# Kernel optimization log

Measured on AMD Instinct MI355X. Metric: run time of the kernel, lower is better.

The kernel has to match this reference:

```python
"""Hybrid decoder trunk: 2 layers over a meta-token-prefixed sequence.

Inputs:
  x                : (BATCH, SEQ, D_MODEL) residual stream
  meta             : (N_META, D_MODEL) learned meta tokens, prepended before layer 0
  norm_mix_g       : (DEPTH, D_MODEL) pre-RMSNorm gains before each token mixer
  norm_mlp_g       : (DEPTH, D_MODEL) pre-RMSNorm gains before each channel mixer
  even_*           : params of even layers (retention + conformer conv head groups)
  odd_*            : params of odd layers (stick-breaking attention)
  mlp_w1, mlp_w2   : (DEPTH, D_MODEL, D_FF), (DEPTH, D_FF, D_MODEL) squared-ReLU MLP
Output: (BATCH, SEQ, D_MODEL) residual stream with meta positions dropped.
"""
import jax, jax.numpy as jnp
from jax import lax

D_MODEL = 1024
BATCH = 8
SEQ = 4096
DEPTH = 2

N_META = 16
CHUNK = 128
PAD_FRONT = (-N_META) % CHUNK
RET_HEADS = 4
RET_QK_DIM = D_MODEL // 8
RET_V_DIM = 2 * RET_QK_DIM
RET_QK_W = RET_HEADS * RET_QK_DIM
RET_V_W = RET_HEADS * RET_V_DIM
CONV_CH = D_MODEL
CONV_WIDTH = 31
MIX_IN_EVEN = 2 * RET_QK_W + 2 * RET_V_W + 2 * CONV_CH
MIX_OUT_EVEN = RET_V_W + CONV_CH
RET_DECAY_OFFSET = 5.0
ROPE_BASE = 10000.0
SB_HEADS = 16
SB_HEAD_DIM = D_MODEL // SB_HEADS
D_FF = 4 * D_MODEL
EPS = 1e-6
N_EVEN = (DEPTH + 1) // 2
N_ODD = DEPTH // 2


def rmsnorm(x, g):
    xf = x.astype(jnp.float32)
    y = xf * lax.rsqrt(jnp.mean(xf * xf, axis=-1, keepdims=True) + EPS) * g.astype(jnp.float32)
    return y.astype(x.dtype)


def layernorm(x, g, b):
    xf = x.astype(jnp.float32)
    mu = jnp.mean(xf, axis=-1, keepdims=True)
    var = jnp.mean(jnp.square(xf - mu), axis=-1, keepdims=True)
    y = (xf - mu) * lax.rsqrt(var + EPS) * g.astype(jnp.float32) + b.astype(jnp.float32)
    return y.astype(x.dtype)


def rotary(x):
    P, d = x.shape[1], x.shape[-1]
    half = d // 2
    inv_freq = ROPE_BASE ** (-jnp.arange(half, dtype=jnp.float32) / half)
    ang = jnp.arange(P, dtype=jnp.float32)[:, None] * inv_freq[None, :]
    cos = jnp.cos(ang)[None, :, None, :]
    sin = jnp.sin(ang)[None, :, None, :]
    x1, x2 = x[..., :half], x[..., half:]
    return jnp.concatenate([x1 * cos - x2 * sin, x1 * sin + x2 * cos], axis=-1)


def retention_chunkwise(q, k, v):
    b, P, H, dk = q.shape
    dv = v.shape[-1]
    n = P // CHUNK
    log_g = jnp.log1p(-jnp.exp2(-RET_DECAY_OFFSET - jnp.arange(H, dtype=jnp.float32)))
    idx = jnp.arange(CHUNK, dtype=jnp.float32)
    diff = idx[:, None] - idx[None, :]
    inner_decay = jnp.where(diff[None] >= 0, jnp.exp(jnp.maximum(diff, 0.0)[None] * log_g[:, None, None]), 0.0)
    qc = q.reshape(b, n, CHUNK, H, dk)
    kc = k.reshape(b, n, CHUNK, H, dk)
    vc = v.reshape(b, n, CHUNK, H, dv)
    scores = jnp.einsum('bnihd,bnjhd->bnhij', qc, kc) * inner_decay
    o_inner = jnp.einsum('bnhij,bnjhe->bnihe', scores, vc)
    k_dec = kc * jnp.exp((CHUNK - 1 - idx)[:, None] * log_g[None, :])[:, :, None]
    kv = jnp.einsum('bnjhd,bnjhe->nbhde', k_dec, vc)
    chunk_decay = jnp.exp(CHUNK * log_g)[None, :, None, None]

    def step(state, kv_n):
        return chunk_decay * state + kv_n, state

    _, prev = lax.scan(step, jnp.zeros((b, H, dk, dv), jnp.float32), kv)
    q_dec = qc * jnp.exp((idx + 1.0)[:, None] * log_g[None, :])[:, :, None]
    o_cross = jnp.einsum('bnihd,nbhde->bnihe', q_dec, prev)
    return (o_inner + o_cross).reshape(b, P, H, dv)


def head_groupnorm(o, g):
    mu = jnp.mean(o, axis=-1, keepdims=True)
    var = jnp.mean(jnp.square(o - mu), axis=-1, keepdims=True)
    return (o - mu) * lax.rsqrt(var + EPS) * g.astype(jnp.float32)


def conformer_conv(u, conv_w, conv_b, ln_g, ln_b):
    a, gate = jnp.split(u, 2, axis=-1)
    hdn = a * jax.nn.sigmoid(gate)
    y = lax.conv_general_dilated(
        hdn, conv_w[:, None, :].astype(hdn.dtype), window_strides=(1,),
        padding=[(CONV_WIDTH - 1, 0)], dimension_numbers=('NWC', 'WIO', 'NWC'),
        feature_group_count=CONV_CH)
    y = y + conv_b.astype(y.dtype)
    return jax.nn.silu(layernorm(y, ln_g, ln_b))


def even_mixer(h, w_in, gn_g, conv_w, conv_b, ln_g, ln_b, w_out):
    b, L, _ = h.shape
    proj = h @ w_in.astype(h.dtype)
    q, k, v, g, u = jnp.split(proj, [RET_QK_W, 2 * RET_QK_W, 2 * RET_QK_W + RET_V_W,
                                     2 * RET_QK_W + 2 * RET_V_W], axis=-1)
    pad = ((0, 0), (PAD_FRONT, 0), (0, 0), (0, 0))
    q = jnp.pad(q.astype(jnp.float32).reshape(b, L, RET_HEADS, RET_QK_DIM), pad)
    k = jnp.pad(k.astype(jnp.float32).reshape(b, L, RET_HEADS, RET_QK_DIM), pad)
    v = jnp.pad(v.astype(jnp.float32).reshape(b, L, RET_HEADS, RET_V_DIM), pad)
    q = rotary(q)
    k = rotary(k) * (RET_QK_DIM ** -0.5)
    o = retention_chunkwise(q, k, v)[:, PAD_FRONT:]
    o = head_groupnorm(o, gn_g).reshape(b, L, RET_V_W).astype(h.dtype)
    o = jax.nn.silu(g) * o
    c = conformer_conv(u, conv_w, conv_b, ln_g, ln_b)
    return jnp.concatenate([o, c], axis=-1) @ w_out.astype(h.dtype)


def stick_breaking(q, k, v, n_pad):
    b, H, P, d = q.shape
    n = P // CHUNK
    scale = d ** -0.5
    key_pos = jnp.arange(P)

    def block(i):
        qb = lax.dynamic_slice_in_dim(q, i * CHUNK, CHUNK, axis=2)
        z = jnp.einsum('bhqd,bhkd->bhqk', qb, k) * scale
        q_pos = i * CHUNK + jnp.arange(CHUNK)
        valid = (key_pos[None, :] < q_pos[:, None]) & (key_pos[None, :] >= n_pad)
        log_keep = jnp.where(valid, jax.nn.log_sigmoid(-z), 0.0)
        after = lax.cumsum(log_keep, axis=3, reverse=True) - log_keep
        w = jnp.where(valid, jnp.exp(jax.nn.log_sigmoid(z) + after), 0.0)
        return jnp.einsum('bhqk,bhkd->bhqd', w, v)

    out = lax.map(block, jnp.arange(n))
    return jnp.transpose(out, (1, 0, 3, 2, 4)).reshape(b, P, H, d)


def odd_mixer(h, w_qkv, qn_g, kn_g, w_o):
    b, L, _ = h.shape
    qkv = h @ w_qkv.astype(h.dtype)
    q, k, v = jnp.split(qkv, 3, axis=-1)
    q = rmsnorm(q.reshape(b, L, SB_HEADS, SB_HEAD_DIM), qn_g)
    k = rmsnorm(k.reshape(b, L, SB_HEADS, SB_HEAD_DIM), kn_g)
    v = v.reshape(b, L, SB_HEADS, SB_HEAD_DIM)
    pad = ((0, 0), (PAD_FRONT, 0), (0, 0), (0, 0))
    to_bhpd = lambda t: jnp.transpose(jnp.pad(t.astype(jnp.float32), pad), (0, 2, 1, 3))
    o = stick_breaking(to_bhpd(q), to_bhpd(k), to_bhpd(v), PAD_FRONT)[:, PAD_FRONT:]
    o = o.reshape(b, L, D_MODEL).astype(h.dtype)
    return o @ w_o.astype(h.dtype)


def sq_relu_mlp(h, w1, w2):
    return jnp.square(jax.nn.relu(h @ w1.astype(h.dtype))) @ w2.astype(h.dtype)


def setup_inputs(seed: int = 0) -> dict:
    key = jax.random.key(seed)
    ks = jax.random.split(key, 17)
    nrm = lambda kk, shape, s: jax.random.normal(kk, shape, jnp.float32) * s
    return {
        "x": nrm(ks[0], (BATCH, SEQ, D_MODEL), 1.0),
        "meta": nrm(ks[1], (N_META, D_MODEL), 1.0),
        "norm_mix_g": 1.0 + nrm(ks[2], (DEPTH, D_MODEL), 0.02),
        "norm_mlp_g": 1.0 + nrm(ks[3], (DEPTH, D_MODEL), 0.02),
        "even_w_in": nrm(ks[4], (N_EVEN, D_MODEL, MIX_IN_EVEN), D_MODEL ** -0.5),
        "even_ret_gn_g": 1.0 + nrm(ks[5], (N_EVEN, RET_HEADS, RET_V_DIM), 0.02),
        "even_conv_w": nrm(ks[6], (N_EVEN, CONV_WIDTH, CONV_CH), CONV_WIDTH ** -0.5),
        "even_conv_b": nrm(ks[7], (N_EVEN, CONV_CH), 0.01),
        "even_conv_ln_g": 1.0 + nrm(ks[8], (N_EVEN, CONV_CH), 0.02),
        "even_conv_ln_b": nrm(ks[9], (N_EVEN, CONV_CH), 0.01),
        "even_w_out": nrm(ks[10], (N_EVEN, MIX_OUT_EVEN, D_MODEL), MIX_OUT_EVEN ** -0.5),
        "odd_w_qkv": nrm(ks[11], (N_ODD, D_MODEL, 3 * D_MODEL), D_MODEL ** -0.5),
        "odd_q_norm_g": 1.0 + nrm(ks[12], (N_ODD, SB_HEAD_DIM), 0.02),
        "odd_k_norm_g": 1.0 + nrm(ks[13], (N_ODD, SB_HEAD_DIM), 0.02),
        "odd_w_o": nrm(ks[14], (N_ODD, D_MODEL, D_MODEL), D_MODEL ** -0.5),
        "mlp_w1": nrm(ks[15], (DEPTH, D_MODEL, D_FF), D_MODEL ** -0.5),
        "mlp_w2": nrm(ks[16], (DEPTH, D_FF, D_MODEL), D_FF ** -0.5),
    }


def reference(x, meta, norm_mix_g, norm_mlp_g, even_w_in, even_ret_gn_g, even_conv_w,
              even_conv_b, even_conv_ln_g, even_conv_ln_b, even_w_out, odd_w_qkv,
              odd_q_norm_g, odd_k_norm_g, odd_w_o, mlp_w1, mlp_w2):
    b = x.shape[0]
    meta_b = jnp.broadcast_to(meta[None].astype(x.dtype), (b, N_META, D_MODEL))
    h = jnp.concatenate([meta_b, x], axis=1)
    for layer in range(DEPTH):
        j = layer // 2
        hn = rmsnorm(h, norm_mix_g[layer])
        if layer % 2 == 0:
            mix = even_mixer(hn, even_w_in[j], even_ret_gn_g[j], even_conv_w[j], even_conv_b[j],
                             even_conv_ln_g[j], even_conv_ln_b[j], even_w_out[j])
        else:
            mix = odd_mixer(hn, odd_w_qkv[j], odd_q_norm_g[j], odd_k_norm_g[j], odd_w_o[j])
        h = h + mix
        h = h + sq_relu_mlp(rmsnorm(h, norm_mlp_g[layer]), mlp_w1[layer], mlp_w2[layer])
    return h[:, N_META:]
```

## Files before the change

### kernel.hip

```cpp
#include <hip/hip_runtime.h>
#include <hip/hip_cooperative_groups.h>
#include <cstdio>
#include <cstdint>
namespace cg = cooperative_groups;
__host__ __device__ __forceinline__ int rowbase(int pm) { return (pm >> 4) * 4224 + 128 + (pm & 15) * 256; }
namespace pg8 {
#define PG8_LAS __attribute__((address_space(3)))
typedef unsigned short bf16_t;
typedef short bf16x8 __attribute__((ext_vector_type(8)));
typedef float f32x4 __attribute__((ext_vector_type(4)));
typedef unsigned u32x4 __attribute__((ext_vector_type(4)));
constexpr int BM = 256, BK = 64, HALF = 128, HTB = HALF * BK * 2  , STAGE_BYTES = 8 * HTB, NXCD = 8, WGM = 8;

__host__ __device__ __forceinline__ int lds_byte(int r, int c) { const int st = (r >> 4) * 2 + (c >> 5), rr = r & 15, cc = c & 31, ob = rr * 64 + cc * 2; return st * 1024 + (ob ^ (((ob >> 9) & 1) << 5)); }
__host__ __device__ __forceinline__ void stage_rc(int b, int& R, int& C) { const int st = b / 1024, sb = b % 1024, swz = sb ^ (((sb >> 9) & 1) << 5); R = (st >> 1) * 16 + swz / 64; C = (st & 1) * 32 + (swz % 64) / 2; }
__host__ __device__ __forceinline__ int perm32(int rho) { const int n = rho >> 4, i = rho & 15; return 8 * (i >> 2) + 4 * n + (i & 3); }

struct Unit { int pm, pn; };
struct Gemm { const bf16_t* A; const bf16_t* Bt; int M, N, K; };

struct StaticOrder {
    int nM, nN, nwg, G, c;
    __host__ __device__ void init(int M, int N, int G_, int c_) { nM = M / BM; nN = N / BM; nwg = nM * nN; G = G_; c = c_; }
    __host__ __device__ bool next(int i, Unit& u) const {
        const long L = (long)i * G + c; if (L >= nwg) return false;
        int wgid = (int)L; { const int q = nwg / NXCD, r = nwg % NXCD, xcd = wgid % NXCD, off = wgid / NXCD; wgid = (xcd < r ? xcd * (q + 1) : r * (q + 1) + (xcd - r) * q) + off; }
        const int nig = WGM * nN, gid = wgid / nig, fm = gid * WGM, gsz = (nM - fm) < WGM ? (nM - fm) : WGM;
        u.pm = fm + ((wgid % nig) % gsz); u.pn = (wgid % nig) / gsz; return true;
    }
    __device__ __forceinline__ void a_ready(const Unit&) const {}
    __device__ __forceinline__ void done(const Unit&) const {}
};

template <class Epi, class Sched, bool ALIGN_EPI = false, bool SP2 = false>
__device__ __forceinline__ void gemm_phase(PG8_LAS unsigned char* lds, const Gemm g, const Sched& S, const Epi& E) {
    int tid_l = threadIdx.x; asm volatile("" : "+v"(tid_l));
    const int tid = tid_l, wid = __builtin_amdgcn_readfirstlane(tid >> 6), lane = tid & 63, wr = wid >> 2, wc = wid & 3, fr = lane & 15, fq = lane >> 4;
    const int K = g.K, nt = K / BK;
    unsigned voffA[2], voffB[2];
#pragma unroll
    for (int i = 0; i < 2; ++i) { int R, C; stage_rc(tid * 16 + i * 8192, R, C); const int Rb = Epi::PERM ? ((R & ~31) + perm32(R & 31)) : R;
        voffA[i] = (unsigned)(R * K + C) * 2u; voffB[i] = (unsigned)(Rb * K + C) * 2u; }
    const size_t kstep = (size_t)(BK * 2);
    const size_t hstep = (size_t)HALF * K * 2;
    const size_t tstep = 2 * hstep;
    const unsigned ldsw = (unsigned)wid * 1024u;
    const int aoff = lds_byte(wr * 64 + fr, fq * 8), boff = lds_byte(wc * 32 + fr, fq * 8);
#define PG8_SA(b, h) (((b) * 2 + (h)) * HTB)
#define PG8_SB(b, h) ((4 + (b) * 2 + (h)) * HTB)
#define PG8_STAGE(bufoff, gbase, voff) do { _Pragma("unroll") for (int _i = 0; _i < 2; ++_i) \
        __builtin_amdgcn_global_load_lds((const unsigned*)((const char*)(gbase) + (voff)[_i]), (PG8_LAS unsigned*)(lds + (bufoff) + ldsw + _i * 8192), 16, 0, 0); } while (0)
#define PG8_LDA(dst, b, h) do { _Pragma("unroll") for (int m = 0; m < 4; ++m) _Pragma("unroll") for (int k = 0; k < 2; ++k) dst[m][k] = *(const PG8_LAS bf16x8*)(lds + PG8_SA(b, h) + aoff + m * 2048 + k * 1024); } while (0)
#define PG8_LDB(dst, b, h) do { _Pragma("unroll") for (int n = 0; n < 2; ++n) _Pragma("unroll") for (int k = 0; k < 2; ++k) dst[n][k] = *(const PG8_LAS bf16x8*)(lds + PG8_SB(b, h) + boff + n * 2048 + k * 1024); } while (0)
#define PG8_MMA(ai, bj, At, Bt) do { __builtin_amdgcn_s_setprio(1); _Pragma("unroll") for (int m = 0; m < 4; ++m) _Pragma("unroll") for (int n = 0; n < 2; ++n) _Pragma("unroll") for (int k = 0; k < 2; ++k) \
        acc[ai][bj][m][n] = __builtin_amdgcn_mfma_f32_16x16x32_bf16(Bt[n][k], At[m][k], acc[ai][bj][m][n], 0, 0, 0); __builtin_amdgcn_s_setprio(0); } while (0)
#define PG8_WAIT_V(n) asm volatile("s_waitcnt vmcnt(" #n ")" ::: "memory")
#define PG8_WAIT_L(n) asm volatile("s_waitcnt lgkmcnt(" #n ")" ::: "memory")
#define PG8_BAR __builtin_amdgcn_s_barrier()
#define PG8_SCHED __builtin_amdgcn_sched_barrier(0)
    Unit cur, nxt; int ui = 0;
    if (!S.next(0, cur)) return;
    f32x4 acc[2][2][4][2];
#pragma unroll
    for (int a = 0; a < 2; ++a)
#pragma unroll
        for (int b = 0; b < 2; ++b)
#pragma unroll
            for (int m = 0; m < 4; ++m)
#pragma unroll
                for (int n = 0; n < 2; ++n) acc[a][b][m][n] = (f32x4){0.f, 0.f, 0.f, 0.f};
    bf16x8 At[4][2], B0[2][2], B1[2][2];
    const char* cA = (const char*)g.A + (size_t)rowbase(cur.pm) * (size_t)(K * 2); const char* cB = (const char*)g.Bt + (size_t)cur.pn * tstep;
    S.a_ready(cur);
    if constexpr (SP2) {
        PG8_STAGE(PG8_SB(0, 0), cB, voffB); PG8_STAGE(PG8_SB(0, 1), cB + hstep, voffB); PG8_STAGE(PG8_SA(0, 0), cA, voffA); PG8_STAGE(PG8_SA(0, 1), cA + hstep, voffA);
        if (wr == 1) PG8_BAR;
        PG8_WAIT_V(2); PG8_BAR;
        PG8_STAGE(PG8_SB(1, 0), cB + kstep, voffB); PG8_STAGE(PG8_SA(1, 0), cA + kstep, voffA); PG8_STAGE(PG8_SB(1, 1), cB + hstep + kstep, voffB);
        PG8_WAIT_V(6); PG8_BAR;
    } else {
        PG8_STAGE(PG8_SB(0, 0), cB, voffB); PG8_STAGE(PG8_SA(0, 0), cA, voffA); PG8_STAGE(PG8_SB(0, 1), cB + hstep, voffB); PG8_STAGE(PG8_SA(0, 1), cA + hstep, voffA);
        if (wr == 1) PG8_BAR;
        PG8_WAIT_V(4); PG8_BAR;
        PG8_STAGE(PG8_SB(1, 0), cB + kstep, voffB); PG8_STAGE(PG8_SA(1, 0), cA + kstep, voffA); PG8_STAGE(PG8_SB(1, 1), cB + hstep + kstep, voffB);
        PG8_WAIT_V(6); PG8_BAR;
    }
    for (;;) {
        const bool has_next = S.next(ui + 1, nxt);
        const char* nA = has_next ? (const char*)g.A + (size_t)rowbase(nxt.pm) * (size_t)(K * 2) : cA; const char* nB = has_next ? (const char*)g.Bt + (size_t)nxt.pn * tstep : cB;
        for (int t = 0; t < nt; t += 2) {
            const bool last = (t == nt - 2);
            const char* a1 = cA + (size_t)(t + 1) * kstep;
            const char* a2 = last ? nA : cA + (size_t)(t + 2) * kstep; const char* b2 = last ? nB : cB + (size_t)(t + 2) * kstep;
            const char* a3 = a2 + kstep; const char* b3 = b2 + kstep;
            if (last && has_next) S.a_ready(nxt);
            if constexpr (SP2) {
            PG8_LDB(B0, 0, 0); PG8_LDB(B1, 0, 1); PG8_SCHED; PG8_LDA(At, 0, 0); PG8_STAGE(PG8_SA(1, 1), a1 + hstep, voffA);
            PG8_WAIT_V(8); PG8_WAIT_L(0); PG8_BAR; PG8_MMA(0, 0, At, B0); PG8_MMA(0, 1, At, B1); PG8_BAR; PG8_SCHED;
            PG8_LDA(At, 0, 1); PG8_STAGE(PG8_SB(0, 0), b2, voffB); PG8_STAGE(PG8_SB(0, 1), b2 + hstep, voffB); PG8_STAGE(PG8_SA(0, 0), a2, voffA);
            PG8_WAIT_V(8); PG8_WAIT_L(0); PG8_BAR; PG8_MMA(1, 0, At, B0); PG8_MMA(1, 1, At, B1); PG8_BAR; PG8_SCHED;
            PG8_LDB(B0, 1, 0); PG8_LDB(B1, 1, 1); PG8_SCHED; PG8_LDA(At, 1, 0); PG8_STAGE(PG8_SA(0, 1), a2 + hstep, voffA);
            PG8_WAIT_V(8); PG8_WAIT_L(0); PG8_BAR; PG8_MMA(0, 0, At, B0); PG8_MMA(0, 1, At, B1); PG8_BAR; PG8_SCHED;
            PG8_LDA(At, 1, 1); PG8_STAGE(PG8_SB(1, 0), b3, voffB); PG8_STAGE(PG8_SB(1, 1), b3 + hstep, voffB); PG8_STAGE(PG8_SA(1, 0), a3, voffA);
            PG8_WAIT_V(8); PG8_WAIT_L(0); PG8_BAR; PG8_MMA(1, 0, At, B0); PG8_MMA(1, 1, At, B1); PG8_BAR; PG8_SCHED;
            } else {
            PG8_LDB(B0, 0, 0); PG8_SCHED; PG8_LDA(At, 0, 0); PG8_STAGE(PG8_SA(1, 1), a1 + hstep, voffA);
            PG8_WAIT_L(8); PG8_BAR; PG8_WAIT_L(0); PG8_MMA(0, 0, At, B0); PG8_BAR; PG8_SCHED;
            PG8_LDB(B1, 0, 1); PG8_STAGE(PG8_SB(0, 0), b2, voffB);
            PG8_BAR; PG8_WAIT_L(0); PG8_MMA(0, 1, At, B1); PG8_BAR;
            PG8_LDA(At, 0, 1); PG8_STAGE(PG8_SA(0, 0), a2, voffA);
            PG8_BAR; PG8_WAIT_L(0); PG8_MMA(1, 0, At, B0); PG8_BAR; PG8_SCHED;
            PG8_STAGE(PG8_SB(0, 1), b2 + hstep, voffB);
            PG8_WAIT_V(6); PG8_BAR; PG8_MMA(1, 1, At, B1); PG8_BAR;
            PG8_LDB(B0, 1, 0); PG8_SCHED; PG8_LDA(At, 1, 0); PG8_STAGE(PG8_SA(0, 1), a2 + hstep, voffA);
            PG8_WAIT_L(8); PG8_BAR; PG8_WAIT_L(0); PG8_MMA(0, 0, At, B0); PG8_BAR; PG8_SCHED;
            PG8_LDB(B1, 1, 1); PG8_STAGE(PG8_SB(1, 0), b3, voffB);
            PG8_BAR; PG8_WAIT_L(0); PG8_MMA(0, 1, At, B1); PG8_BAR;
            PG8_LDA(At, 1, 1); PG8_STAGE(PG8_SA(1, 0), a3, voffA);
            PG8_BAR; PG8_WAIT_L(0); PG8_MMA(1, 0, At, B0); PG8_BAR; PG8_SCHED;
            PG8_STAGE(PG8_SB(1, 1), b3 + hstep, voffB);
            PG8_WAIT_V(6); PG8_BAR; PG8_MMA(1, 1, At, B1); PG8_BAR;
            }
// ... 153 lines not shown
                        *(u32x4*)(qk + (size_t)row * 1024 + 256 * pn + 128 * bj + 32 * wc + 8 * fq) = w;
                    }
                } else if (pn < 8) {
#pragma unroll
                    for (int bj = 0; bj < 2; ++bj) {
                        const f32x4 a = acc[ai][bj][m][0] * rs, b = acc[ai][bj][m][1] * rs;
                        u32x4 w; w.x = pk2(a[0], a[1]); w.y = pk2(a[2], a[3]); w.z = pk2(b[0], b[1]); w.w = pk2(b[2], b[3]);
                        *(u32x4*)(v + (size_t)row * 1024 + 256 * (pn - 4) + 128 * bj + 32 * wc + 8 * fq) = w;
                    }
                } else if (pn < 12) {
#pragma unroll
                    for (int bj = 0; bj < 2; ++bj) {
                        f32x4 a = acc[ai][bj][m][0] * rs, b = acc[ai][bj][m][1] * rs;
#pragma unroll
                        for (int i = 0; i < 4; ++i) { a[i] = a[i] * sigmoidf_(a[i]); b[i] = b[i] * sigmoidf_(b[i]); }
                        u32x4 w; w.x = pk2(a[0], a[1]); w.y = pk2(a[2], a[3]); w.z = pk2(b[0], b[1]); w.w = pk2(b[2], b[3]);
                        *(u32x4*)(gs + (size_t)row * 1024 + 256 * (pn - 8) + 128 * bj + 32 * wc + 8 * fq) = w;
                    }
                } else {
#pragma unroll
                    for (int bj = 0; bj < 2; ++bj) {
                        const f32x4 a = acc[ai][bj][m][0] * rs, g = acc[ai][bj][m][1] * rs;
                        float o[4];
#pragma unroll
                        for (int i = 0; i < 4; ++i) o[i] = a[i] * sigmoidf_(g[i]);
                        u32x2 w; w.x = pk2(o[0], o[1]); w.y = pk2(o[2], o[3]);
                        *(u32x2*)(hdn + (size_t)row * 1024 + 128 * (pn - 12) + 64 * bj + 16 * wc + 4 * fq) = w;
                    }
                }
            }
    }
};

template <bool BASE_F32, bool OUT_F32>
struct EpiRes {
    static constexpr bool PERM = true, AFTER_DRAIN = false;
    const float* bx; float* ox; bf16_t* hb; float* ssp;
    __device__ __forceinline__ void operator()(const AccT& acc, const pg8::Unit& u, int wr, int wc, int fr, int fq) const {
        const int col0 = u.pn * 256 + wc * 32 + 8 * fq, rb = rowbase(u.pm);
        if (BASE_F32) {
#pragma unroll
            for (int ai = 0; ai < 2; ++ai) {
                f32x4 base[4][2][2];
#pragma unroll
                for (int m = 0; m < 4; ++m) { const size_t off = (size_t)(u.pm * 256 + ai * 128 + wr * 64 + m * 16 + fr) * DM;
#pragma unroll
                    for (int bj = 0; bj < 2; ++bj) { base[m][bj][0] = *(const f32x4*)(bx + off + col0 + 128 * bj); base[m][bj][1] = *(const f32x4*)(bx + off + col0 + 128 * bj + 4); } }
#pragma unroll
                for (int m = 0; m < 4; ++m) {
                    const int row = rb + ai * 128 + wr * 64 + m * 16 + fr;
                    float ss = 0.f;
#pragma unroll
                    for (int bj = 0; bj < 2; ++bj) {
                        const f32x4 h0 = base[m][bj][0] + acc[ai][bj][m][0], h1 = base[m][bj][1] + acc[ai][bj][m][1];
                        ss += (h0[0] * h0[0] + h0[1] * h0[1]) + (h0[2] * h0[2] + h0[3] * h0[3]) + (h1[0] * h1[0] + h1[1] * h1[1]) + (h1[2] * h1[2] + h1[3] * h1[3]);
                        u32x4 w; w.x = pk2(h0[0], h0[1]); w.y = pk2(h0[2], h0[3]); w.z = pk2(h1[0], h1[1]); w.w = pk2(h1[2], h1[3]);
                        *(u32x4*)(hb + (size_t)row * 1024 + col0 + 128 * bj) = w;
                    }
                    ss += __shfl_xor(ss, 16); ss += __shfl_xor(ss, 32);
                    if (fq == 0) ssp[(size_t)row * 16 + u.pn * 4 + wc] = ss;
                }
            }
        } else {
            u32x4 base[2][4][2];
#pragma unroll
            for (int ai = 0; ai < 2; ++ai)
#pragma unroll
                for (int m = 0; m < 4; ++m) { const int row = rb + ai * 128 + wr * 64 + m * 16 + fr;
#pragma unroll
                    for (int bj = 0; bj < 2; ++bj) base[ai][m][bj] = *(const u32x4*)(hb + (size_t)row * 1024 + col0 + 128 * bj); }
#pragma unroll
            for (int ai = 0; ai < 2; ++ai)
#pragma unroll
                for (int m = 0; m < 4; ++m) {
                    const int loc = ai * 128 + wr * 64 + m * 16 + fr, row = rb + loc;
                    const size_t off = (size_t)(u.pm * 256 + loc) * DM;
                    float ss = 0.f;
#pragma unroll
                    for (int bj = 0; bj < 2; ++bj) {
                        const u32x4 bv = base[ai][m][bj];
                        const f32x4 h0 = (f32x4){bf_lo(bv.x), bf_hi(bv.x), bf_lo(bv.y), bf_hi(bv.y)} + acc[ai][bj][m][0];
                        const f32x4 h1 = (f32x4){bf_lo(bv.z), bf_hi(bv.z), bf_lo(bv.w), bf_hi(bv.w)} + acc[ai][bj][m][1];
                        if (OUT_F32) {
                            *(f32x4*)(ox + off + col0 + 128 * bj) = h0;
                            *(f32x4*)(ox + off + col0 + 128 * bj + 4) = h1;
                        } else {
                            ss += (h0[0] * h0[0] + h0[1] * h0[1]) + (h0[2] * h0[2] + h0[3] * h0[3]) + (h1[0] * h1[0] + h1[1] * h1[1]) + (h1[2] * h1[2] + h1[3] * h1[3]);
                            u32x4 w; w.x = pk2(h0[0], h0[1]); w.y = pk2(h0[2], h0[3]); w.z = pk2(h1[0], h1[1]); w.w = pk2(h1[2], h1[3]);
                            *(u32x4*)(hb + (size_t)row * 1024 + col0 + 128 * bj) = w;
                        }
                    }
                    if (!OUT_F32) {
                        ss += __shfl_xor(ss, 16); ss += __shfl_xor(ss, 32);
                        if (fq == 0) ssp[(size_t)row * 16 + u.pn * 4 + wc] = ss;
                    }
                }
        }
    }
};

struct EpiUp {
    static constexpr bool PERM = true, AFTER_DRAIN = false;
    const float* ssp; bf16_t* hid; LAS float* tab;
// ... 94 lines not shown
        const int lc = n0 + n; const int prow = MODE == 1 ? l2p_in(lc) : (MODE == 2 ? l2p_qkv(lc) : lc);
        u32x4 o; o.x = pk2(s[0 * 33], s[1 * 33]); o.y = pk2(s[2 * 33], s[3 * 33]); o.z = pk2(s[4 * 33], s[5 * 33]); o.w = pk2(s[6 * 33], s[7 * 33]);
        *(u32x4*)(WT + (size_t)prow * K + k0 + 8 * c) = o; }
    LDS_WAIT();
}

__device__ __forceinline__ void phase0(CParams& P, LAS unsigned char* lds, int tid) {
    const int lane = tid & 63, wave = tid >> 6;
    const int gw = blockIdx.x * 8 + wave, NGW = gridDim.x * 8;
    LAS float* scr = (LAS float*)(lds + wave * 16384);
    unsigned char* ws = P.ws;
    constexpr int I_IN = 16 * 160, I_OUT = 32 * 32, I_W1 = 16 * 128, I_W2 = 64 * 32, I_QKV = 16 * 96, I_O = 16 * 32;
    constexpr int NITEMS = I_IN + I_OUT + 2 * I_W1 + 2 * I_W2 + I_QKV + I_O;
    for (int it = gw; it < NITEMS; it += NGW) {
        int r = it;
        if (r < I_IN) { p0_transpose_item<1>(P.even_w_in, 1024, 5120, (bf16_t*)(ws + WS_WIN), P.norm_mix_g, scr, r, lane); continue; } r -= I_IN;
        if (r < I_OUT) { p0_transpose_item<0>(P.even_w_out, 2048, 1024, (bf16_t*)(ws + WS_WOUT), nullptr, scr, r, lane); continue; } r -= I_OUT;
        if (r < I_W1) { p0_transpose_item<0>(P.mlp_w1, 1024, 4096, (bf16_t*)(ws + WS_W1), P.norm_mlp_g, scr, r, lane); continue; } r -= I_W1;
        if (r < I_W1) { p0_transpose_item<0>(P.mlp_w1 + (size_t)1024 * 4096, 1024, 4096, (bf16_t*)(ws + WS_W1) + (size_t)4096 * 1024, P.norm_mlp_g + 1024, scr, r, lane); continue; } r -= I_W1;
        if (r < I_W2) { p0_transpose_item<0>(P.mlp_w2, 4096, 1024, (bf16_t*)(ws + WS_W2), nullptr, scr, r, lane); continue; } r -= I_W2;
        if (r < I_W2) { p0_transpose_item<0>(P.mlp_w2 + (size_t)1024 * 4096, 4096, 1024, (bf16_t*)(ws + WS_W2) + (size_t)4096 * 1024, nullptr, scr, r, lane); continue; } r -= I_W2;
        if (r < I_QKV) { p0_transpose_item<2>(P.odd_w_qkv, 1024, 3072, (bf16_t*)(ws + WS_WQKV), P.norm_mix_g + 1024, scr, r, lane); continue; } r -= I_QKV;
        p0_transpose_item<0>(P.odd_w_o, 1024, 1024, (bf16_t*)(ws + WS_WO), nullptr, scr, r, lane);
    }
    float* rope = (float*)(ws + WS_ROPE);
    for (int i = blockIdx.x * NTHR + tid; i < PP * 64; i += gridDim.x * NTHR) {
        const int p = i >> 6, d = i & 63;
        const float inv = exp2f(-(float)d * 0.20762050593046014f);
        const float ang = (float)p * inv;
        double t = (double)ang * 0.15915494309189535; t -= floor(t);
        const float tf = (float)t;
        rope[2 * i] = __builtin_amdgcn_cosf(tf); rope[2 * i + 1] = __builtin_amdgcn_sinf(tf);
    }
    bf16_t* hb = (bf16_t*)(ws + WS_R0);
    float* rs0 = (float*)(ws + WS_SS);
    for (int m0 = 2 * gw; m0 < NB * SEQ; m0 += 2 * NGW) {
        f32x4 v[2][4];
#pragma unroll
        for (int q = 0; q < 2; ++q) { const f32x4* xr = (const f32x4*)(P.x + (size_t)(m0 + q) * DM) + lane;
#pragma unroll
            for (int j = 0; j < 4; ++j) v[q][j] = xr[64 * j]; }
#pragma unroll
        for (int q = 0; q < 2; ++q) {
            const int m = m0 + q, row = rowbase(m >> 8) + (m & 255);
            u32x2* o8 = (u32x2*)(hb + (size_t)row * 1024) + lane;
            float ss = 0.f;
#pragma unroll
            for (int j = 0; j < 4; ++j) { const f32x4 t = v[q][j]; ss += (t.x * t.x + t.y * t.y) + (t.z * t.z + t.w * t.w); u32x2 w; w.x = pk2(t.x, t.y); w.y = pk2(t.z, t.w); o8[64 * j] = w; }
            ss = wave_sum(ss);
            if (lane == 0) rs0[row] = rsqrtf(ss * (1.0f / 1024.0f) + 1e-6f);
        }
    }
    for (int i = gw; i < NB * PADF; i += NGW) {
        const int b = i / PADF, p = i - b * PADF; const size_t row = (size_t)b * PP + p;
        const u32x4 z = (u32x4){0u, 0u, 0u, 0u};
        u32x4* d4 = (u32x4*)(ws + WS_R4 + row * 2048) + lane; d4[0] = z; d4[64] = z;
        u32x4* d1 = (u32x4*)(ws + WS_R1 + row * 2048) + lane; d1[0] = z; d1[64] = z;
        u32x4* d3 = (u32x4*)(ws + WS_R3 + row * 2048) + lane; d3[0] = z; d3[64] = z;
    }
}

template <int NCOL, bool ABF, bool NORM, int UNR = 2>
__device__ __forceinline__ void meta_wave(const void* Aptr, int K, const bf16_t* Wt, const int (&wrow)[NCOL], int w, int lane, float (&out)[2][NCOL], float (&rs)[2]) {
    float q0 = 0.f, q1 = 0.f;
#pragma unroll
    for (int c = 0; c < NCOL; ++c) { out[0][c] = 0.f; out[1][c] = 0.f; }
#pragma unroll UNR
    for (int kc = lane; kc < (K >> 3); kc += 64) {
        float a0[8], a1[8];
        if (ABF) {
            const u32x4 u0 = *(const u32x4*)((const bf16_t*)Aptr + (size_t)(2 * w) * K + 8 * kc), u1 = *(const u32x4*)((const bf16_t*)Aptr + (size_t)(2 * w + 1) * K + 8 * kc);
            a0[0] = bf_lo(u0.x); a0[1] = bf_hi(u0.x); a0[2] = bf_lo(u0.y); a0[3] = bf_hi(u0.y); a0[4] = bf_lo(u0.z); a0[5] = bf_hi(u0.z); a0[6] = bf_lo(u0.w); a0[7] = bf_hi(u0.w);
            a1[0] = bf_lo(u1.x); a1[1] = bf_hi(u1.x); a1[2] = bf_lo(u1.y); a1[3] = bf_hi(u1.y); a1[4] = bf_lo(u1.z); a1[5] = bf_hi(u1.z); a1[6] = bf_lo(u1.w); a1[7] = bf_hi(u1.w);
        } else {
            const f32x4* p0 = (const f32x4*)((const float*)Aptr + (size_t)(2 * w) * K + 8 * kc); const f32x4* p1 = (const f32x4*)((const float*)Aptr + (size_t)(2 * w + 1) * K + 8 * kc);
            const f32x4 x0 = p0[0], x1 = p0[1], y0 = p1[0], y1 = p1[1];
#pragma unroll
            for (int i = 0; i < 4; ++i) { a0[i] = x0[i]; a0[4 + i] = x1[i]; a1[i] = y0[i]; a1[4 + i] = y1[i]; }
// ... 130 lines not shown
        const int jp = u & 63, cgi = u >> 6;
        const u32x4 a = *(const u32x4*)(src + (size_t)(2 * jp) * ld + cgi * 8), b = *(const u32x4*)(src + (size_t)(2 * jp + 1) * ld + cgi * 8);
        LAS unsigned* d = (LAS unsigned*)(dst + (cgi * 8) * 272 + jp * 4);
        d[0 * 68] = (a.x & 0xffffu) | (b.x << 16); d[1 * 68] = (a.x >> 16) | (b.x & 0xffff0000u);
        d[2 * 68] = (a.y & 0xffffu) | (b.y << 16); d[3 * 68] = (a.y >> 16) | (b.y & 0xffff0000u);
        d[4 * 68] = (a.z & 0xffffu) | (b.z << 16); d[5 * 68] = (a.z >> 16) | (b.z & 0xffff0000u);
        d[6 * 68] = (a.w & 0xffffu) | (b.w << 16); d[7 * 68] = (a.w >> 16) | (b.w & 0xffff0000u);
    }
}
template <int NU>
__device__ __forceinline__ void tload_issue(u32x4 (&a)[NU], u32x4 (&b)[NU], const bf16_t* src, int ld, int tid) {
#pragma unroll
    for (int i = 0; i < NU; ++i) { const int u = tid + i * NTHR, jp = u & 63, cgi = u >> 6;
        a[i] = *(const u32x4*)(src + (size_t)(2 * jp) * ld + cgi * 8); b[i] = *(const u32x4*)(src + (size_t)(2 * jp + 1) * ld + cgi * 8); }
}
template <int NU>
__device__ __forceinline__ void tload_store(const u32x4 (&a)[NU], const u32x4 (&b)[NU], LAS unsigned char* dst, int tid) {
#pragma unroll
    for (int i = 0; i < NU; ++i) { const int u = tid + i * NTHR, jp = u & 63, cgi = u >> 6;
        LAS unsigned* d = (LAS unsigned*)(dst + (cgi * 8) * 272 + jp * 4);
        d[0 * 68] = (a[i].x & 0xffffu) | (b[i].x << 16); d[1 * 68] = (a[i].x >> 16) | (b[i].x & 0xffff0000u);
        d[2 * 68] = (a[i].y & 0xffffu) | (b[i].y << 16); d[3 * 68] = (a[i].y >> 16) | (b[i].y & 0xffff0000u);
        d[4 * 68] = (a[i].z & 0xffffu) | (b[i].z << 16); d[5 * 68] = (a[i].z >> 16) | (b[i].z & 0xffff0000u);
        d[6 * 68] = (a[i].w & 0xffffu) | (b[i].w << 16); d[7 * 68] = (a[i].w >> 16) | (b[i].w & 0xffff0000u); }
}
constexpr int RET_KS = 0, RET_VT = 34816, RET_RED = 34816 + 69632;

__device__ __forceinline__ void ret_partial_item(CParams& P, LAS unsigned char* lds, int item, int tid) {
    asm volatile("" : "+v"(tid));
    const int lane = tid & 63, w = tid >> 6, l32 = lane & 31, hh = lane >> 5;
    int b, n, h;
    if (item < 128) { b = 0; n = item >> 2; h = item & 3; } else { const int j = item - 128; b = 1 + j / 124; const int r = j - (b - 1) * 124; n = 1 + (r >> 2); h = r & 3; }
    const bf16_t* qk = (const bf16_t*)(P.ws + WS_R4); const bf16_t* v = (const bf16_t*)(P.ws + WS_R1);
    bf16_t* G = (n == 0) ? (bf16_t*)P.out + (size_t)(1024 + h) * 32768 : (bf16_t*)P.out + ((size_t)((b * 4 + h) * 32 + n)) * 32768;
    const size_t R0 = (size_t)b * PP + 128 * n;
    {
        u32x4 ka[2], kb[2], va[4], vb[4];
        tload_issue<2>(ka, kb, qk + R0 * 1024 + 512 + h * 128, 1024, tid);
        tload_issue<4>(va, vb, v + R0 * 1024 + h * 256, 1024, tid);
        tload_store<2>(ka, kb, lds + RET_KS, tid);
        tload_store<4>(va, vb, lds + RET_VT, tid);
    }
    __syncthreads();
    const int dt = w & 3, eh = w >> 2;
    f32x16 acc[4];
#pragma unroll
    for (int et = 0; et < 4; ++et)
#pragma unroll
        for (int r = 0; r < 16; ++r) acc[et][r] = 0.f;
#pragma unroll
    for (int s = 0; s < 8; ++s) {
        const bf16x8 a = *(const LAS bf16x8*)(lds + RET_KS + (32 * dt + l32) * 272 + (16 * s + 8 * hh) * 2);
#pragma unroll
        for (int et = 0; et < 4; ++et) {
            const bf16x8 bb = *(const LAS bf16x8*)(lds + RET_VT + (32 * (4 * eh + et) + l32) * 272 + (16 * s + 8 * hh) * 2);
            acc[et] = MFMA32(a, bb, acc[et]);
        }
    }
    __syncthreads();
#pragma unroll
    for (int et = 0; et < 4; ++et)
#pragma unroll
        for (int g = 0; g < 4; ++g) {
            u32x2 o; o.x = pk2(acc[et][4 * g], acc[et][4 * g + 1]); o.y = pk2(acc[et][4 * g + 2], acc[et][4 * g + 3]);
            *(LAS u32x2*)(lds + RET_VT + (32 * (4 * eh + et) + l32) * 272 + (32 * dt + 8 * g + 4 * hh) * 2) = o;
        }
    __syncthreads();
// ... 49 lines not shown
        for (int q = 0; q < 2; ++q) { const float mean = s[q] * (1.0f / 1024.0f);
#pragma unroll
            for (int j = 0; j < 4; ++j) { y[q][j] = y[q][j] - mean; qv[q] += (y[q][j].x * y[q][j].x + y[q][j].y * y[q][j].y) + (y[q][j].z * y[q][j].z + y[q][j].w * y[q][j].w); } }
#pragma unroll
        for (int o = 1; o < 64; o <<= 1) { qv[0] += __shfl_xor(qv[0], o); qv[1] += __shfl_xor(qv[1], o); }
#pragma unroll
        for (int q = 0; q < 2; ++q) {
            const float rstd = rsqrtf(qv[q] * (1.0f / 1024.0f) + 1e-6f);
            const size_t row = Rb + p0 + TW * w + q0 + q;
#pragma unroll
            for (int j = 0; j < 4; ++j) {
                f32x4 o = y[q][j] * rstd * lg[j] + lb[j];
#pragma unroll
                for (int i = 0; i < 4; ++i) o[i] = o[i] * sigmoidf_(o[i]);
                u32x2 wv; wv.x = pk2(o[0], o[1]); wv.y = pk2(o[2], o[3]);
                *(u32x2*)(mix + row * 2048 + 1024 + 4 * lane + 256 * j) = wv;
            }
        }
    }
    __syncthreads();
}

__device__ __forceinline__ void ret_scan(CParams& P, int tid) {
    bf16_t* G = (bf16_t*)P.out;
    for (int c = blockIdx.x * NTHR + tid; c < 32 * 4096; c += gridDim.x * NTHR) {
        const int bh = c >> 12, off = (c & 4095) * 8, h = bh & 3;
        const float lam = fexp2(128.0f * lg2gamma(h));
        bf16_t* ptr = G + (size_t)bh * 32 * 32768 + off;
        float S[8];
#pragma unroll
        for (int k = 0; k < 8; ++k) S[k] = 0.f;
#pragma unroll 8
        for (int n = 0; n < 32; ++n) {
            const u32x4 g = (n == 0) ? *(const u32x4*)(G + (size_t)(1024 + h) * 32768 + off) : *(const u32x4*)(ptr + (size_t)n * 32768);
            S[0] = lam * (S[0] + bf_lo(g.x)); S[1] = lam * (S[1] + bf_hi(g.x)); S[2] = lam * (S[2] + bf_lo(g.y)); S[3] = lam * (S[3] + bf_hi(g.y));
            S[4] = lam * (S[4] + bf_lo(g.z)); S[5] = lam * (S[5] + bf_hi(g.z)); S[6] = lam * (S[6] + bf_lo(g.w)); S[7] = lam * (S[7] + bf_hi(g.w));
            u32x4 o; o.x = pk2(S[0], S[1]); o.y = pk2(S[2], S[3]); o.z = pk2(S[4], S[5]); o.w = pk2(S[6], S[7]);
            *(u32x4*)(ptr + (size_t)n * 32768) = o;
        }
    }
}

__device__ __forceinline__ void ret_out_item(CParams& P, LAS unsigned char* lds, int item, int tid) {
    asm volatile("" : "+v"(tid));
    const int lane = tid & 63, w = tid >> 6, l32 = lane & 31, hh = lane >> 5;
    const int b = item / 132, rem = item - b * 132, n = rem >> 2, h = rem & 3;
    const bf16_t* qk = (const bf16_t*)(P.ws + WS_R4); const bf16_t* v = (const bf16_t*)(P.ws + WS_R1); const bf16_t* gs = (const bf16_t*)(P.ws + WS_R2);
    bf16_t* mix = (bf16_t*)(P.ws + WS_R0);
    const size_t R0 = (size_t)b * PP + 128 * n;
    const int ib = w & 3, eh = w >> 2;
    bf16x8 qf[8];
    {
        u32x4 kt[4], va[4], vb[4];
#pragma unroll
        for (int i = 0; i < 4; ++i) { const int c = tid + i * NTHR; kt[i] = *(const u32x4*)(qk + (R0 + (c >> 4)) * 1024 + 512 + h * 128 + (c & 15) * 8); }
        tload_issue<4>(va, vb, v + R0 * 1024 + h * 256, 1024, tid);
#pragma unroll
        for (int s = 0; s < 8; ++s) qf[s] = *(const bf16x8*)(qk + (R0 + 32 * ib + l32) * 1024 + h * 128 + 16 * s + 8 * hh);
#pragma unroll
        for (int i = 0; i < 4; ++i) { const int c = tid + i * NTHR; *(LAS u32x4*)(lds + RET_KS + (c >> 4) * 272 + (c & 15) * 16) = kt[i]; }
        tload_store<4>(va, vb, lds + RET_VT, tid);
    }
    const bf16_t* prev = (const bf16_t*)P.out + ((size_t)((b * 4 + h) * 32 + (n > 0 ? n - 1 : 0))) * 32768;
    bf16x8 pf[4][4];
    if (n > 0) {
#pragma unroll
        for (int s = 0; s < 4; ++s)
// ... 283 lines not shown
    }
    nloc = mine > 0u ? mine : 1u; nx = cnt > 0u ? cnt : 1u;
}

__device__ __forceinline__ void xcd_barrier(const XcdBarrier& b) {
    asm volatile("s_waitcnt vmcnt(0)" ::: "memory");
    __syncthreads();
    if (threadIdx.x == 0) {
        unsigned* bar = b.bar;
        __builtin_amdgcn_s_waitcnt(0);
        unsigned nloc = b.st[0], nx = b.st[1];
        if (nloc == 0u) { xcd_barrier_complete(bar, b.x, nloc, nx); b.st[0] = nloc; b.st[1] = nx; }
        const unsigned old = xb_add(&bar[XB_XSUB(b.x)], 1u);
        const unsigned gen = old / nloc;
        if (old + 1u == (gen + 1u) * nloc) {
            __builtin_amdgcn_fence(__ATOMIC_RELEASE, "agent");
            asm volatile("s_waitcnt vmcnt(0)" ::: "memory");
            const unsigned og = xb_add(&bar[XB_TOP], 1u);
            const unsigned tg = og / nx;
            if (og + 1u == (tg + 1u) * nx) xb_add(&bar[XB_TOPGEN], 1u);
            else XB_SPIN(xb_ld(&bar[XB_TOPGEN]) == tg, bar);
            __builtin_amdgcn_fence(__ATOMIC_ACQUIRE, "agent");
            xb_add(&bar[XB_XGEN(b.x)], 1u);
            asm volatile("s_waitcnt vmcnt(0)" ::: "memory");
        } else {
            XB_SPIN(xb_ld(&bar[XB_XGEN(b.x)]) == gen, bar);
            __builtin_amdgcn_fence(__ATOMIC_ACQUIRE, "agent");
            asm volatile("s_waitcnt vmcnt(0)" ::: "memory");
        }
    }
    __syncthreads();
}

#define GEMM_PHASE(EPI, Aptr, Bptr, N_, K_, E_) do { pg8::Gemm g_{(const pg8::bf16_t*)(Aptr), (const pg8::bf16_t*)(Bptr), NB * SEQ, (N_), (K_)}; pg8::StaticOrder S_; S_.init(NB * SEQ, (N_), (int)gridDim.x, (int)blockIdx.x); \
    pg8::gemm_phase<EPI, pg8::StaticOrder, true, true>(lds, g_, S_, E_); } while (0)
#define META_TASKS(FN, NT) do { RETID(); for (int t_ = blockIdx.x; t_ < (NT); t_ += gridDim.x) FN(KP, lds, t_, tid); asm volatile("s_waitcnt vmcnt(0)" ::: "memory"); __syncthreads(); } while (0)

__global__ void __launch_bounds__(NTHR) mega_fwd(Params Punused) {
    extern __shared__ __attribute__((aligned(16))) unsigned char lds_raw[];
    LAS unsigned char* lds = (LAS unsigned char*)lds_raw;
    cg::grid_group grid = cg::this_grid();
    int tid = threadIdx.x;
#define RETID() do { tid = threadIdx.x; asm volatile("" : "+v"(tid)); } while (0)
#define ws (KP.ws)
#define ss1 ((float*)(ws + WS_SS) + (size_t)RP * 16)
#define ss2 ((float*)(ws + WS_SS) + (size_t)RP * 32)
#define ss3 ((float*)(ws + WS_SS) + (size_t)RP * 48)
    volatile LAS unsigned* bst = (volatile LAS unsigned*)(lds + 139264);
    if (tid < 2) bst[tid] = 0u;
#define GBAR() xcd_barrier(xbar)
    RETID();
    if (blockIdx.x == 0) for (int i = tid; i < XCD_BAR_WORDS; i += NTHR) ((volatile unsigned*)(ws + WS_BAR))[i] = 0u;
    phase0(KP, lds, tid);
    grid.sync();
    const XcdBarrier xbar = xcd_barrier_post((unsigned*)(ws + WS_BAR), bst);
    META_TASKS(meta_in, 320);
    { EpiIn E{(const float*)(ws + WS_SS), (bf16_t*)(ws + WS_R4), (bf16_t*)(ws + WS_R1), (bf16_t*)(ws + WS_R2), (bf16_t*)(ws + WS_R3)};
      GEMM_PHASE(EpiIn, ws + WS_R0, ws + WS_WIN, 5120, 1024, E); }
    GBAR();
    RETID();
    for (int it = blockIdx.x; it < 996 + 1025 + 4; it += gridDim.x) {
        if (it < 996) ret_partial_item(KP, lds, it, tid);
        else if (it == 996) conv_item<16>(KP, lds, 0, PADF, tid);
        else if (it < 996 + 1025) { const int ci = it - 997; conv_item<32>(KP, lds, ci >> 7, 128 + 32 * (ci & 127), tid); }
        else ret_out_item(KP, lds, it - (996 + 1025), tid);
    }
    GBAR();
    RETID();
    ret_scan(KP, tid);
    GBAR();
    RETID();
    for (int it = blockIdx.x; it < NB * 32 * 4; it += gridDim.x) ret_out_item(KP, lds, (it >> 7) * 132 + 4 + (it & 127), tid);
    GBAR();
    META_TASKS(meta_out, 256);
    { typedef EpiRes<true, false> EpiR0; EpiR0 E{KP.x, nullptr, (bf16_t*)(ws + WS_R4), ss1};
      GEMM_PHASE(EpiR0, ws + WS_R0, ws + WS_WOUT, 1024, 2048, E); }
    GBAR();
    META_TASKS(meta_up, 256);
    { EpiUp E{ss1, (bf16_t*)(ws + WS_R0), (LAS float*)(lds + RS_TAB_OFF)}; GEMM_PHASE(EpiUp, ws + WS_R4, ws + WS_W1, 4096, 1024, E); }
    GBAR();
    META_TASKS(meta_down, 256);
    { typedef EpiRes<false, false> EpiR1; EpiR1 E{nullptr, nullptr, (bf16_t*)(ws + WS_R4), ss2};
      GEMM_PHASE(EpiR1, ws + WS_R0, ws + WS_W2, 1024, 4096, E); }
    GBAR();
    META_TASKS(meta_kv, 128);
    { EpiQkv E{ss2, KP.odd_qn_g, KP.odd_kn_g, (bf16_t*)(ws + WS_R0), (LAS float*)(lds + RS_TAB_OFF)};
      GEMM_PHASE(EpiQkv, ws + WS_R4, ws + WS_WQKV, 3072, 1024, E); }
    GBAR();
    RETID();
    for (int it = blockIdx.x; it < NB * 16 * 17; it += gridDim.x) attn_item(KP, lds, it, tid);
    GBAR();
    { typedef EpiRes<false, false> EpiR1; EpiR1 E{nullptr, nullptr, (bf16_t*)(ws + WS_R4), ss3};
      GEMM_PHASE(EpiR1, ws + WS_R2, ws + WS_WO, 1024, 1024, E); }
    GBAR();
    { EpiUp E{ss3, (bf16_t*)(ws + WS_R0), (LAS float*)(lds + RS_TAB_OFF)}; GEMM_PHASE(EpiUp, ws + WS_R4, ws + WS_W1 + (size_t)4096 * 1024 * 2, 4096, 1024, E); }
    GBAR();
    { typedef EpiRes<false, true> EpiR2; EpiR2 E{nullptr, KP.out, (bf16_t*)(ws + WS_R4), nullptr};
      GEMM_PHASE(EpiR2, ws + WS_R0, ws + WS_W2 + (size_t)4096 * 1024 * 2, 1024, 4096, E); }
#undef ws
#undef ss1
#undef ss2
#undef ss3
}

extern "C" void kernel_launch(void* const* d_in, const int* in_sizes, int n_in, void* d_out, int out_size, void* d_ws, size_t ws_size, hipStream_t stream) {
    static int grid_blocks = 0;
    if (grid_blocks == 0) {
        if (n_in != 17 || ws_size < WS_END) { fprintf(stderr, "kernel_launch: unexpected inputs (n_in %d, ws %zu, need %zu)\n", n_in, ws_size, (size_t)WS_END); grid_blocks = -1; return; }
        int dev = 0, cus = 0, per_cu = 0;
        (void)hipGetDevice(&dev);
        (void)hipDeviceGetAttribute(&cus, hipDeviceAttributeMultiprocessorCount, dev);
        if (hipFuncSetAttribute((const void*)mega_fwd, hipFuncAttributeMaxDynamicSharedMemorySize, LDS_BYTES) != hipSuccess) fprintf(stderr, "kernel_launch: hipFuncSetAttribute failed\n");
        if (hipOccupancyMaxActiveBlocksPerMultiprocessor(&per_cu, (const void*)mega_fwd, NTHR, LDS_BYTES) != hipSuccess || per_cu < 1) { fprintf(stderr, "kernel_launch: occupancy query gave %d; using 1\n", per_cu); per_cu = 1; }
        (void)hipGetLastError();
        if (cus <= 0) cus = 256;
        grid_blocks = cus * per_cu;
    }
    if (grid_blocks < 0) return;
    Params p{};
    const float** pp = (const float**)&p;
    for (int i = 0; i < 17; ++i) pp[i] = (const float*)d_in[i];
    p.out = (float*)d_out; p.ws = (unsigned char*)d_ws;
    void* args[] = {&p};
    hipError_t e = hipLaunchCooperativeKernel((const void*)mega_fwd, dim3(grid_blocks), dim3(NTHR), args, LDS_BYTES, stream);
    if (e != hipSuccess) fprintf(stderr, "cooperative launch failed: %s (grid %d)\n", hipGetErrorString(e), grid_blocks);
}
```

Baseline: 2.128 ms.

## Stage bf16 input in output buffer compactly and reuse as residual base

```diff
diff --git a/kernel.hip b/kernel.hip
--- a/kernel.hip
+++ b/kernel.hip
@@ -17,7 +17,7 @@
 __host__ __device__ __forceinline__ int perm32(int rho) { const int n = rho >> 4, i = rho & 15; return 8 * (i >> 2) + 4 * n + (i & 3); }
 
 struct Unit { int pm, pn; };
-struct Gemm { const bf16_t* A; const bf16_t* Bt; int M, N, K; };
+struct Gemm { const bf16_t* A; const bf16_t* Bt; int M, N, K; int compactA; };
 
 struct StaticOrder {
     int nM, nN, nwg, G, c;
@@ -70,7 +70,7 @@
 #pragma unroll
                 for (int n = 0; n < 2; ++n) acc[a][b][m][n] = (f32x4){0.f, 0.f, 0.f, 0.f};
     bf16x8 At[4][2], B0[2][2], B1[2][2];
-    const char* cA = (const char*)g.A + (size_t)rowbase(cur.pm) * (size_t)(K * 2); const char* cB = (const char*)g.Bt + (size_t)cur.pn * tstep;
+    const char* cA = (const char*)g.A + (size_t)(g.compactA ? cur.pm * 256 : rowbase(cur.pm)) * (size_t)(K * 2); const char* cB = (const char*)g.Bt + (size_t)cur.pn * tstep;
     S.a_ready(cur);
     if constexpr (SP2) {
         PG8_STAGE(PG8_SB(0, 0), cB, voffB); PG8_STAGE(PG8_SB(0, 1), cB + hstep, voffB); PG8_STAGE(PG8_SA(0, 0), cA, voffA); PG8_STAGE(PG8_SA(0, 1), cA + hstep, voffA);
@@ -87,7 +87,7 @@
     }
     for (;;) {
         const bool has_next = S.next(ui + 1, nxt);
-        const char* nA = has_next ? (const char*)g.A + (size_t)rowbase(nxt.pm) * (size_t)(K * 2) : cA; const char* nB = has_next ? (const char*)g.Bt + (size_t)nxt.pn * tstep : cB;
+        const char* nA = has_next ? (const char*)g.A + (size_t)(g.compactA ? nxt.pm * 256 : rowbase(nxt.pm)) * (size_t)(K * 2) : cA; const char* nB = has_next ? (const char*)g.Bt + (size_t)nxt.pn * tstep : cB;
         for (int t = 0; t < nt; t += 2) {
             const bool last = (t == nt - 2);
             const char* a1 = cA + (size_t)(t + 1) * kstep;
@@ -307,13 +307,13 @@
     }
 };
 
-template <bool BASE_F32, bool OUT_F32>
+template <int BASE  , bool OUT_F32>
 struct EpiRes {
     static constexpr bool PERM = true, AFTER_DRAIN = false;
     const float* bx; float* ox; bf16_t* hb; float* ssp;
     __device__ __forceinline__ void operator()(const AccT& acc, const pg8::Unit& u, int wr, int wc, int fr, int fq) const {
         const int col0 = u.pn * 256 + wc * 32 + 8 * fq, rb = rowbase(u.pm);
-        if (BASE_F32) {
+        if (BASE == 0) {
 #pragma unroll
             for (int ai = 0; ai < 2; ++ai) {
                 f32x4 base[4][2][2];
@@ -342,8 +342,9 @@
             for (int ai = 0; ai < 2; ++ai)
 #pragma unroll
                 for (int m = 0; m < 4; ++m) { const int row = rb + ai * 128 + wr * 64 + m * 16 + fr;
-#pragma unroll
-                    for (int bj = 0; bj < 2; ++bj) base[ai][m][bj] = *(const u32x4*)(hb + (size_t)row * 1024 + col0 + 128 * bj); }
+                    const bf16_t* bsrc = (BASE == 2) ? (const bf16_t*)bx + (size_t)(u.pm * 256 + ai * 128 + wr * 64 + m * 16 + fr) * 1024 : hb + (size_t)row * 1024;
+#pragma unroll
+                    for (int bj = 0; bj < 2; ++bj) base[ai][m][bj] = *(const u32x4*)(bsrc + col0 + 128 * bj); }
 #pragma unroll
             for (int ai = 0; ai < 2; ++ai)
 #pragma unroll
@@ -504,7 +505,7 @@
         const float tf = (float)t;
         rope[2 * i] = __builtin_amdgcn_cosf(tf); rope[2 * i + 1] = __builtin_amdgcn_sinf(tf);
     }
-    bf16_t* hb = (bf16_t*)(ws + WS_R0);
+    bf16_t* hb = (bf16_t*)P.out + (size_t)NB * SEQ * DM;
     float* rs0 = (float*)(ws + WS_SS);
     for (int m0 = 2 * gw; m0 < NB * SEQ; m0 += 2 * NGW) {
         f32x4 v[2][4];
@@ -515,7 +516,7 @@
 #pragma unroll
         for (int q = 0; q < 2; ++q) {
             const int m = m0 + q, row = rowbase(m >> 8) + (m & 255);
-            u32x2* o8 = (u32x2*)(hb + (size_t)row * 1024) + lane;
+            u32x2* o8 = (u32x2*)(hb + (size_t)m * 1024) + lane;
             float ss = 0.f;
 #pragma unroll
             for (int j = 0; j < 4; ++j) { const f32x4 t = v[q][j]; ss += (t.x * t.x + t.y * t.y) + (t.z * t.z + t.w * t.w); u32x2 w; w.x = pk2(t.x, t.y); w.y = pk2(t.z, t.w); o8[64 * j] = w; }
@@ -712,7 +713,7 @@
     int b, n, h;
     if (item < 128) { b = 0; n = item >> 2; h = item & 3; } else { const int j = item - 128; b = 1 + j / 124; const int r = j - (b - 1) * 124; n = 1 + (r >> 2); h = r & 3; }
     const bf16_t* qk = (const bf16_t*)(P.ws + WS_R4); const bf16_t* v = (const bf16_t*)(P.ws + WS_R1);
-    bf16_t* G = (n == 0) ? (bf16_t*)P.out + (size_t)(1024 + h) * 32768 : (bf16_t*)P.out + ((size_t)((b * 4 + h) * 32 + n)) * 32768;
+    bf16_t* G = (n == 0) ? (bf16_t*)(P.ws + WS_HIDM) + (size_t)h * 32768 : (bf16_t*)P.out + ((size_t)((b * 4 + h) * 32 + n)) * 32768;
     const size_t R0 = (size_t)b * PP + 128 * n;
     {
         u32x4 ka[2], kb[2], va[4], vb[4];
@@ -828,7 +829,7 @@
         for (int k = 0; k < 8; ++k) S[k] = 0.f;
 #pragma unroll 8
         for (int n = 0; n < 32; ++n) {
-            const u32x4 g = (n == 0) ? *(const u32x4*)(G + (size_t)(1024 + h) * 32768 + off) : *(const u32x4*)(ptr + (size_t)n * 32768);
+            const u32x4 g = (n == 0) ? *(const u32x4*)((const bf16_t*)(P.ws + WS_HIDM) + (size_t)h * 32768 + off) : *(const u32x4*)(ptr + (size_t)n * 32768);
             S[0] = lam * (S[0] + bf_lo(g.x)); S[1] = lam * (S[1] + bf_hi(g.x)); S[2] = lam * (S[2] + bf_lo(g.y)); S[3] = lam * (S[3] + bf_hi(g.y));
             S[4] = lam * (S[4] + bf_lo(g.z)); S[5] = lam * (S[5] + bf_hi(g.z)); S[6] = lam * (S[6] + bf_lo(g.w)); S[7] = lam * (S[7] + bf_hi(g.w));
             u32x4 o; o.x = pk2(S[0], S[1]); o.y = pk2(S[2], S[3]); o.z = pk2(S[4], S[5]); o.w = pk2(S[6], S[7]);
@@ -1178,7 +1179,8 @@
     __syncthreads();
 }
 
-#define GEMM_PHASE(EPI, Aptr, Bptr, N_, K_, E_) do { pg8::Gemm g_{(const pg8::bf16_t*)(Aptr), (const pg8::bf16_t*)(Bptr), NB * SEQ, (N_), (K_)}; pg8::StaticOrder S_; S_.init(NB * SEQ, (N_), (int)gridDim.x, (int)blockIdx.x); \
+#define GEMM_COMPACT_A 0
+#define GEMM_PHASE(EPI, Aptr, Bptr, N_, K_, E_) do { pg8::Gemm g_{(const pg8::bf16_t*)(Aptr), (const pg8::bf16_t*)(Bptr), NB * SEQ, (N_), (K_), GEMM_COMPACT_A}; pg8::StaticOrder S_; S_.init(NB * SEQ, (N_), (int)gridDim.x, (int)blockIdx.x); \
     pg8::gemm_phase<EPI, pg8::StaticOrder, true, true>(lds, g_, S_, E_); } while (0)
 #define META_TASKS(FN, NT) do { RETID(); for (int t_ = blockIdx.x; t_ < (NT); t_ += gridDim.x) FN(KP, lds, t_, tid); asm volatile("s_waitcnt vmcnt(0)" ::: "memory"); __syncthreads(); } while (0)
 
@@ -1202,7 +1204,11 @@
     const XcdBarrier xbar = xcd_barrier_post((unsigned*)(ws + WS_BAR), bst);
     META_TASKS(meta_in, 320);
     { EpiIn E{(const float*)(ws + WS_SS), (bf16_t*)(ws + WS_R4), (bf16_t*)(ws + WS_R1), (bf16_t*)(ws + WS_R2), (bf16_t*)(ws + WS_R3)};
-      GEMM_PHASE(EpiIn, ws + WS_R0, ws + WS_WIN, 5120, 1024, E); }
+#undef GEMM_COMPACT_A
+#define GEMM_COMPACT_A 1
+      GEMM_PHASE(EpiIn, (bf16_t*)KP.out + (size_t)NB * SEQ * DM, ws + WS_WIN, 5120, 1024, E); }
+#undef GEMM_COMPACT_A
+#define GEMM_COMPACT_A 0
     GBAR();
     RETID();
     for (int it = blockIdx.x; it < 996 + 1025 + 4; it += gridDim.x) {
@@ -1219,14 +1225,14 @@
     for (int it = blockIdx.x; it < NB * 32 * 4; it += gridDim.x) ret_out_item(KP, lds, (it >> 7) * 132 + 4 + (it & 127), tid);
     GBAR();
     META_TASKS(meta_out, 256);
-    { typedef EpiRes<true, false> EpiR0; EpiR0 E{KP.x, nullptr, (bf16_t*)(ws + WS_R4), ss1};
+    { typedef EpiRes<2, false> EpiR0; EpiR0 E{(const float*)((bf16_t*)KP.out + (size_t)NB * SEQ * DM), nullptr, (bf16_t*)(ws + WS_R4), ss1};
       GEMM_PHASE(EpiR0, ws + WS_R0, ws + WS_WOUT, 1024, 2048, E); }
     GBAR();
     META_TASKS(meta_up, 256);
     { EpiUp E{ss1, (bf16_t*)(ws + WS_R0), (LAS float*)(lds + RS_TAB_OFF)}; GEMM_PHASE(EpiUp, ws + WS_R4, ws + WS_W1, 4096, 1024, E); }
     GBAR();
     META_TASKS(meta_down, 256);
-    { typedef EpiRes<false, false> EpiR1; EpiR1 E{nullptr, nullptr, (bf16_t*)(ws + WS_R4), ss2};
+    { typedef EpiRes<1, false> EpiR1; EpiR1 E{nullptr, nullptr, (bf16_t*)(ws + WS_R4), ss2};
       GEMM_PHASE(EpiR1, ws + WS_R0, ws + WS_W2, 1024, 4096, E); }
     GBAR();
     META_TASKS(meta_kv, 128);
@@ -1236,12 +1242,12 @@
     RETID();
     for (int it = blockIdx.x; it < NB * 16 * 17; it += gridDim.x) attn_item(KP, lds, it, tid);
     GBAR();
-    { typedef EpiRes<false, false> EpiR1; EpiR1 E{nullptr, nullptr, (bf16_t*)(ws + WS_R4), ss3};
+    { typedef EpiRes<1, false> EpiR1; EpiR1 E{nullptr, nullptr, (bf16_t*)(ws + WS_R4), ss3};
       GEMM_PHASE(EpiR1, ws + WS_R2, ws + WS_WO, 1024, 1024, E); }
     GBAR();
     { EpiUp E{ss3, (bf16_t*)(ws + WS_R0), (LAS float*)(lds + RS_TAB_OFF)}; GEMM_PHASE(EpiUp, ws + WS_R4, ws + WS_W1 + (size_t)4096 * 1024 * 2, 4096, 1024, E); }
     GBAR();
-    { typedef EpiRes<false, true> EpiR2; EpiR2 E{nullptr, KP.out, (bf16_t*)(ws + WS_R4), nullptr};
+    { typedef EpiRes<1, true> EpiR2; EpiR2 E{nullptr, KP.out, (bf16_t*)(ws + WS_R4), nullptr};
       GEMM_PHASE(EpiR2, ws + WS_R0, ws + WS_W2 + (size_t)4096 * 1024 * 2, 1024, 4096, E); }
 #undef ws
 #undef ss1
```

New measurement: 2.136 ms (median of 2 runs). Within noise of the previous version (+0.4%).
